# Optimization experiments

Measured on AMD Instinct MI355X. Metric: run time of the kernel, lower is better.

Reference implementation:

```python
"""Two-layer hybrid decoder trunk (interleaved + parallel token mixers, macaron SwiGLU, sandwich RMSNorm).

Layer 0 (even): x += 1/2 * post(SwiGLU_a(pre(x)))
                x += post(W_out [MLA(heads 0..7) || ConformerConv(groups 0..7)] (W_in pre(x)))
                x += 1/2 * post(SwiGLU_b(pre(x)))
Layer 1 (odd):  same macaron pair around a chunked causal gMLP spatial-gating unit (8 head groups).

Inputs:  x (BATCH, SEQ, D_MODEL) float32, positions (BATCH, SEQ) int32, plus parameters.
Output:  (BATCH, SEQ, D_MODEL).
"""
import jax, jax.numpy as jnp
from jax import lax

D_MODEL = 2048
BATCH = 16
SEQ = 2048
DEPTH = 2

N_EVEN = (DEPTH + 1) // 2
N_ODD = DEPTH // 2
D_FF = 5632
EPS = 1e-6
V_HEAD = 128
MLA_HEADS = (D_MODEL // 2) // V_HEAD
QK_NOPE = 128
QK_ROPE = 64
Q_LORA = 512
KV_LORA = 512
ROPE_THETA = 10000.0
Q_BLOCK = 128
CONV_CH = D_MODEL - MLA_HEADS * V_HEAD
CONV_GROUPS = 8
CONV_WIDTH = 31
GM_WIDTH = D_MODEL
GM_GROUPS = 8
CHUNK = 128
OFF_KV = Q_LORA
OFF_KR = Q_LORA + KV_LORA
OFF_CONV = Q_LORA + KV_LORA + QK_ROPE
IN_EVEN = OFF_CONV + 2 * CONV_CH


def rmsnorm(x, g):
    xf = x.astype(jnp.float32)
    y = xf * lax.rsqrt(jnp.mean(xf * xf, axis=-1, keepdims=True) + EPS)
    return (y * g.astype(jnp.float32)).astype(x.dtype)


def layernorm(x, g, b):
    xf = x.astype(jnp.float32)
    mu = jnp.mean(xf, axis=-1, keepdims=True)
    var = jnp.mean(jnp.square(xf - mu), axis=-1, keepdims=True)
    y = (xf - mu) * lax.rsqrt(var + EPS)
    return (y * g.astype(jnp.float32) + b.astype(jnp.float32)).astype(x.dtype)


def swiglu(x, w_gate, w_up, w_down):
    return (jax.nn.silu(x @ w_gate) * (x @ w_up)) @ w_down


def apply_rope(x, cos, sin):
    half = x.shape[-1] // 2
    x1, x2 = x[..., :half], x[..., half:]
    return jnp.concatenate([x1 * cos - x2 * sin, x2 * cos + x1 * sin], axis=-1)


def mla_attention(c_q, c_kv, k_rope, cos, sin, q_norm_g, kv_norm_g, w_uq, w_ukv):
    B, S, _ = c_q.shape
    q = (rmsnorm(c_q, q_norm_g) @ w_uq).reshape(B, S, MLA_HEADS, QK_NOPE + QK_ROPE)
    q_nope = q[..., :QK_NOPE]
    q_pe = apply_rope(q[..., QK_NOPE:], cos[:, :, None, :], sin[:, :, None, :])
    kv = (rmsnorm(c_kv, kv_norm_g) @ w_ukv).reshape(B, S, MLA_HEADS, QK_NOPE + V_HEAD)
    k_nope, v = kv[..., :QK_NOPE], kv[..., QK_NOPE:]
    k_pe = apply_rope(k_rope, cos, sin)
    scale = (QK_NOPE + QK_ROPE) ** -0.5
    n_blk = S // Q_BLOCK
    qn_b = q_nope.reshape(B, n_blk, Q_BLOCK, MLA_HEADS, QK_NOPE).transpose(1, 0, 2, 3, 4)
    qp_b = q_pe.reshape(B, n_blk, Q_BLOCK, MLA_HEADS, QK_ROPE).transpose(1, 0, 2, 3, 4)
    key_idx = jnp.arange(S)

    def block(args):
        qn, qp, i = args
        s = (jnp.einsum('bqhd,bkhd->bhqk', qn, k_nope)
             + jnp.einsum('bqhr,bkr->bhqk', qp, k_pe)).astype(jnp.float32) * scale
        q_idx = i * Q_BLOCK + jnp.arange(Q_BLOCK)
        s = jnp.where(key_idx[None, :] <= q_idx[:, None], s, -jnp.inf)
        p = jax.nn.softmax(s, axis=-1).astype(v.dtype)
        return jnp.einsum('bhqk,bkhd->bqhd', p, v)

    o = lax.map(block, (qn_b, qp_b, jnp.arange(n_blk)))
    return o.transpose(1, 0, 2, 3, 4).reshape(B, S, MLA_HEADS * V_HEAD)


def conformer_conv(h, conv_w, conv_b, norm_g, norm_b):
    B, S, _ = h.shape
    a, gate = h[..., :CONV_CH], h[..., CONV_CH:]
    z = a * jax.nn.sigmoid(gate)
    z = lax.conv_general_dilated(z, conv_w[:, None, :], window_strides=(1,),
                                 padding=[(CONV_WIDTH - 1, 0)],
                                 dimension_numbers=('NWC', 'WIO', 'NWC'),
                                 feature_group_count=CONV_CH) + conv_b
    gsz = CONV_CH // CONV_GROUPS
    z = layernorm(z.reshape(B, S, CONV_GROUPS, gsz),
                  norm_g.reshape(CONV_GROUPS, gsz), norm_b.reshape(CONV_GROUPS, gsz))
    return jax.nn.silu(z).reshape(B, S, CONV_CH)


def chunked_sgu(h, v_norm_g, v_norm_b, w_s, b_s):
    B, S, _ = h.shape
    z = jax.nn.gelu(h)
    u, v = z[..., :GM_WIDTH], z[..., GM_WIDTH:]
    v = layernorm(v, v_norm_g, v_norm_b)
    v = v.reshape(B, S // CHUNK, CHUNK, GM_GROUPS, GM_WIDTH // GM_GROUPS)
    w = w_s * jnp.tril(jnp.ones((CHUNK, CHUNK), w_s.dtype))[None]
    s = jnp.einsum('gts,bcsgd->bctgd', w, v) + b_s.T[None, None, :, :, None]
    return u * s.reshape(B, S, GM_WIDTH)


def setup_inputs(seed: int = 0) -> dict:
    key = jax.random.key(seed)
    ks = iter(jax.random.split(key, 48))
    f32 = jnp.float32

    def w(shape, fan_in):
        return jax.random.normal(next(ks), shape, f32) * fan_in ** -0.5

    def gain(shape):
        return 1.0 + 0.02 * jax.random.normal(next(ks), shape, f32)

    def small(shape):
        return 0.02 * jax.random.normal(next(ks), shape, f32)

    x = jax.random.normal(next(ks), (BATCH, SEQ, D_MODEL), f32)
    offs = jax.random.randint(next(ks), (BATCH, 1), 0, 4096, dtype=jnp.int32)
    positions = (offs + jnp.arange(SEQ, dtype=jnp.int32)[None, :]).astype(jnp.int32)
    return {
        "x": x,
        "positions": positions,
        "ffn_a_pre_g": gain((DEPTH, D_MODEL)),
        "ffn_a_post_g": gain((DEPTH, D_MODEL)),
        "ffn_a_w_gate": w((DEPTH, D_MODEL, D_FF), D_MODEL),
        "ffn_a_w_up": w((DEPTH, D_MODEL, D_FF), D_MODEL),
        "ffn_a_w_down": w((DEPTH, D_FF, D_MODEL), D_FF),
        "ffn_b_pre_g": gain((DEPTH, D_MODEL)),
        "ffn_b_post_g": gain((DEPTH, D_MODEL)),
        "ffn_b_w_gate": w((DEPTH, D_MODEL, D_FF), D_MODEL),
        "ffn_b_w_up": w((DEPTH, D_MODEL, D_FF), D_MODEL),
        "ffn_b_w_down": w((DEPTH, D_FF, D_MODEL), D_FF),
        "even_pre_g": gain((N_EVEN, D_MODEL)),
        "even_post_g": gain((N_EVEN, D_MODEL)),
        "even_w_in": w((N_EVEN, D_MODEL, IN_EVEN), D_MODEL),
        "even_q_norm_g": gain((N_EVEN, Q_LORA)),
        "even_kv_norm_g": gain((N_EVEN, KV_LORA)),
        "even_w_uq": w((N_EVEN, Q_LORA, MLA_HEADS * (QK_NOPE + QK_ROPE)), Q_LORA),
        "even_w_ukv": w((N_EVEN, KV_LORA, MLA_HEADS * (QK_NOPE + V_HEAD)), KV_LORA),
        "even_conv_w": w((N_EVEN, CONV_WIDTH, CONV_CH), CONV_WIDTH),
        "even_conv_b": small((N_EVEN, CONV_CH)),
        "even_conv_norm_g": gain((N_EVEN, CONV_CH)),
        "even_conv_norm_b": small((N_EVEN, CONV_CH)),
        "even_w_out": w((N_EVEN, D_MODEL, D_MODEL), D_MODEL),
        "odd_pre_g": gain((N_ODD, D_MODEL)),
        "odd_post_g": gain((N_ODD, D_MODEL)),
        "odd_w_in": w((N_ODD, D_MODEL, 2 * GM_WIDTH), D_MODEL),
        "odd_v_norm_g": gain((N_ODD, GM_WIDTH)),
        "odd_v_norm_b": small((N_ODD, GM_WIDTH)),
        "odd_w_s": w((N_ODD, GM_GROUPS, CHUNK, CHUNK), CHUNK),
        "odd_b_s": gain((N_ODD, GM_GROUPS, CHUNK)),
        "odd_w_out": w((N_ODD, GM_WIDTH, D_MODEL), GM_WIDTH),
    }


def reference(x, positions,
              ffn_a_pre_g, ffn_a_post_g, ffn_a_w_gate, ffn_a_w_up, ffn_a_w_down,
              ffn_b_pre_g, ffn_b_post_g, ffn_b_w_gate, ffn_b_w_up, ffn_b_w_down,
              even_pre_g, even_post_g, even_w_in, even_q_norm_g, even_kv_norm_g,
              even_w_uq, even_w_ukv, even_conv_w, even_conv_b, even_conv_norm_g,
              even_conv_norm_b, even_w_out,
              odd_pre_g, odd_post_g, odd_w_in, odd_v_norm_g, odd_v_norm_b,
              odd_w_s, odd_b_s, odd_w_out):
    inv_freq = ROPE_THETA ** (-jnp.arange(0, QK_ROPE, 2, dtype=jnp.float32) / QK_ROPE)
    ang = positions.astype(jnp.float32)[..., None] * inv_freq
    cos, sin = jnp.cos(ang).astype(x.dtype), jnp.sin(ang).astype(x.dtype)

    for l in range(DEPTH):
        h = rmsnorm(x, ffn_a_pre_g[l])
        x = x + 0.5 * rmsnorm(swiglu(h, ffn_a_w_gate[l], ffn_a_w_up[l], ffn_a_w_down[l]), ffn_a_post_g[l])
        if l % 2 == 0:
            i = l // 2
            h = rmsnorm(x, even_pre_g[i])
            p = h @ even_w_in[i]
            a = mla_attention(p[..., :OFF_KV], p[..., OFF_KV:OFF_KR], p[..., OFF_KR:OFF_CONV],
                              cos, sin, even_q_norm_g[i], even_kv_norm_g[i],
                              even_w_uq[i], even_w_ukv[i])
            c = conformer_conv(p[..., OFF_CONV:], even_conv_w[i], even_conv_b[i],
                               even_conv_norm_g[i], even_conv_norm_b[i])
            y = jnp.concatenate([a, c], axis=-1) @ even_w_out[i]
            x = x + rmsnorm(y, even_post_g[i])
        else:
            i = l // 2
            h = rmsnorm(x, odd_pre_g[i])
            y = chunked_sgu(h @ odd_w_in[i], odd_v_norm_g[i], odd_v_norm_b[i],
                            odd_w_s[i], odd_b_s[i]) @ odd_w_out[i]
            x = x + rmsnorm(y, odd_post_g[i])
        h = rmsnorm(x, ffn_b_pre_g[l])
        x = x + 0.5 * rmsnorm(swiglu(h, ffn_b_w_gate[l], ffn_b_w_up[l], ffn_b_w_down[l]), ffn_b_post_g[l])
    return x
```

## Files before the change

kernel.hip:

```cpp
#include <hip/hip_runtime.h>
#include <hip/hip_cooperative_groups.h>
#include <cstdio>
#include <cstdint>
#include <cmath>
#include <cstddef>
namespace cg = cooperative_groups;

#ifndef REPEAT_MASK
#define REPEAT_MASK 0
#endif
#ifndef BAR_TRIPLE
#define BAR_TRIPLE 0
#endif
#ifndef NORM_DUMMY
#define NORM_DUMMY 0
#endif
#ifndef PG8_SP2
#define PG8_SP2 1
#endif
#ifndef MK_DEBUG_MULTI
#define MK_DEBUG_MULTI 0
#endif

#define LAS __attribute__((address_space(3)))
typedef unsigned short bf16_t;
typedef short bf16x8 __attribute__((ext_vector_type(8)));
typedef float f32x4 __attribute__((ext_vector_type(4)));
typedef float f32x2 __attribute__((ext_vector_type(2)));
typedef unsigned u32x4 __attribute__((ext_vector_type(4)));
typedef unsigned u32x2 __attribute__((ext_vector_type(2)));

constexpr int M = 32768, D = 2048, FF = 5632, SEQ = 2048, NBATCH = 16;
constexpr int P_LD = 3328;
constexpr int OFF_CKV = 512, OFF_KR = 1024, OFF_CONV = 1088, OFF_GATE = 2112, OFF_KPE = 3136;
constexpr int QW = 1536;
constexpr float EPS = 1e-6f;
constexpr int NPHASE = 23;

constexpr size_t MiB = 1u << 20;
constexpr size_t WS_WGU = 1 * MiB;
constexpr size_t WS_WD = 177 * MiB;
constexpr size_t WS_WIN_E = 265 * MiB;
constexpr size_t WS_WUQ = 278 * MiB;
constexpr size_t WS_WUKV = 280 * MiB;
constexpr size_t WS_WOUT_E = 282 * MiB;
constexpr size_t WS_WIN_O = 290 * MiB;
constexpr size_t WS_WOUT_O = 306 * MiB;
constexpr size_t WS_CS = 314 * MiB;
constexpr size_t WS_H = 322 * MiB;
constexpr size_t WS_Y = 450 * MiB;
constexpr size_t WS_ACT = 578 * MiB;
constexpr size_t WS_END = 930 * MiB;
constexpr int LDS_BYTES = 147456;

__device__ __forceinline__ unsigned cvt_pk_bf16(float lo, float hi) { unsigned r; asm("v_cvt_pk_bf16_f32 %0, %1, %2" : "=v"(r) : "v"(lo), "v"(hi)); return r; }
__device__ __forceinline__ float bf_lo(unsigned u) { return __uint_as_float(u << 16); }
__device__ __forceinline__ float bf_hi(unsigned u) { return __uint_as_float(u & 0xffff0000u); }
__device__ __forceinline__ float wave_sum(float v) {
#pragma unroll
    for (int o = 1; o < 64; o <<= 1) v += __shfl_xor(v, o);
    return v;
}
__device__ __forceinline__ float fast_sigmoid(float x) { return __builtin_amdgcn_rcpf(1.0f + __builtin_amdgcn_exp2f(-1.4426950408889634f * x)); }
__device__ __forceinline__ float silu_f(float x) { return x * fast_sigmoid(x); }
__device__ __forceinline__ float gelu_tanh_f(float x) {
    const float y = 1.5957691216057308f * (x + 0.044715f * x * x * x);
    return x * fast_sigmoid(y);
}
#define LDS_WAIT() asm volatile("s_waitcnt lgkmcnt(0)" ::: "memory")

namespace pg8 {
constexpr int BM = 256, BK = 64, HALF = 128, HTB = HALF * BK * 2, STAGE_BYTES = 8 * HTB, NXCD = 8, WGM = 8;
__device__ __forceinline__ int lds_byte(int r, int c) { const int st = (r >> 4) * 2 + (c >> 5), rr = r & 15, cc = c & 31, ob = rr * 64 + cc * 2; return st * 1024 + (ob ^ (((ob >> 9) & 1) << 5)); }
__device__ __forceinline__ void stage_rc(int b, int& R, int& C) { const int st = b / 1024, sb = b % 1024, swz = sb ^ (((sb >> 9) & 1) << 5); R = (st >> 1) * 16 + swz / 64; C = (st & 1) * 32 + (swz % 64) / 2; }
__device__ __forceinline__ int perm32(int rho) { const int n = rho >> 4, i = rho & 15; return 8 * (i >> 2) + 4 * n + (i & 3); }

struct Unit { int pm, pn; };
struct Gemm { const bf16_t* A; const bf16_t* Bt; int M, N, K, lda, ldb; };

struct StaticOrder {
    int nM, nN, nwg, G, c;
    __device__ void init(int M_, int N_, int G_, int c_) { nM = M_ / BM; nN = N_ / BM; nwg = nM * nN; G = G_; c = c_; }
    __device__ bool next(int i, Unit& u) const {
        const long L = (long)i * G + c; if (L >= nwg) return false;
        int wgid = (int)L; { const int q = nwg / NXCD, r = nwg % NXCD, xcd = wgid % NXCD, off = wgid / NXCD; wgid = (xcd < r ? xcd * (q + 1) : r * (q + 1) + (xcd - r) * q) + off; }
        const int nig = WGM * nN, gid = wgid / nig, fm = gid * WGM, gsz = (nM - fm) < WGM ? (nM - fm) : WGM;
        u.pm = fm + ((wgid % nig) % gsz); u.pn = (wgid % nig) / gsz; return true;
    }
};


struct EpiSwiGLU {
    bf16_t* O; int ldc;
    __device__ __forceinline__ void operator()(const f32x4 (&acc)[2][2][4][2], const Unit& u, int wr, int wc, int fr, int fq) const {
        const int row0 = u.pm * BM + wr * 64 + fr, col0 = u.pn * HALF + wc * 32 + 8 * fq;
#pragma unroll
        for (int ai = 0; ai < 2; ++ai)
#pragma unroll
            for (int m = 0; m < 4; ++m) {
                bf16_t* rowp = O + (size_t)(row0 + ai * HALF + m * 16) * ldc + col0;
                f32x4 v0, v1;
// ... 38 lines not shown
};
struct EpiQRope {
    bf16_t* O; const float* cs; float qscale;
    __device__ __forceinline__ void operator()(const f32x4 (&acc)[2][2][4][2], const Unit& u, int wr, int wc, int fr, int fq) const {
        const int row0 = u.pm * BM + wr * 64 + fr, col0 = u.pn * BM + wc * 32 + 8 * fq;
#pragma unroll
        for (int ai = 0; ai < 2; ++ai)
#pragma unroll
            for (int m = 0; m < 4; ++m) {
                const int row = row0 + ai * HALF + m * 16;
                bf16_t* rowp = O + (size_t)row * QW + col0;
#pragma unroll
                for (int bj = 0; bj < 2; ++bj) {
                    f32x4 v0 = acc[ai][bj][m][0], v1 = acc[ai][bj][m][1];
                    const int cc = (col0 + bj * HALF) % 192;
                    if (cc >= 128) {
                        const int i0 = (cc - 128) >> 1;
                        const f32x4 c01 = *(const f32x4*)(cs + (size_t)row * 64 + i0 * 2), c23 = *(const f32x4*)(cs + (size_t)row * 64 + i0 * 2 + 4);
                        f32x4 r0, r1;
                        r0[0] = v0[0] * c01[0] - v0[1] * c01[1]; r0[1] = v0[1] * c01[0] + v0[0] * c01[1];
                        r0[2] = v0[2] * c01[2] - v0[3] * c01[3]; r0[3] = v0[3] * c01[2] + v0[2] * c01[3];
                        r1[0] = v1[0] * c23[0] - v1[1] * c23[1]; r1[1] = v1[1] * c23[0] + v1[0] * c23[1];
                        r1[2] = v1[2] * c23[2] - v1[3] * c23[3]; r1[3] = v1[3] * c23[2] + v1[2] * c23[3];
                        v0 = r0; v1 = r1;
                    }
                    v0 = v0 * qscale; v1 = v1 * qscale;
                    u32x4 w; w.x = cvt_pk_bf16(v0[0], v0[1]); w.y = cvt_pk_bf16(v0[2], v0[3]); w.z = cvt_pk_bf16(v1[0], v1[1]); w.w = cvt_pk_bf16(v1[2], v1[3]);
                    *(u32x4*)(rowp + bj * HALF) = w;
                }
                asm volatile("" ::: "memory");
            }
    }
};

struct EpiAny {
    int kind;
    bf16_t* O; int ldc; const float* cs; float qscale;
    __device__ __forceinline__ void operator()(const f32x4 (&acc)[2][2][4][2], const Unit& u, int wr, int wc, int fr, int fq) const {
        if (kind == 0) { EpiSwiGLU e{O, ldc}; e(acc, u, wr, wc, fr, fq); }
        else if (kind == 1) { EpiBf16<0> e{O, ldc}; e(acc, u, wr, wc, fr, fq); }
        else if (kind == 2) { EpiBf16<1> e{O, ldc}; e(acc, u, wr, wc, fr, fq); }
        else { EpiQRope e{O, cs, qscale}; e(acc, u, wr, wc, fr, fq); }
    }
};

template <class Epi>
__device__ __forceinline__ void gemm_phase(LAS unsigned char* lds, const Gemm g, const StaticOrder& S, const Epi& E, const int tid) {
    const int wid = __builtin_amdgcn_readfirstlane(tid >> 6), lane = tid & 63, wr = wid >> 2, wc = wid & 3, fr = lane & 15, fq = lane >> 4;
    const int K = g.K, nt = K / BK;
    unsigned voffA[2], voffB[2];
#pragma unroll
    for (int i = 0; i < 2; ++i) { int R, C; stage_rc(tid * 16 + i * 8192, R, C); const int Rb = (R & ~31) + perm32(R & 31);
        voffA[i] = (unsigned)(R * g.lda + C) * 2u; voffB[i] = (unsigned)(Rb * g.ldb + C) * 2u; }
    const size_t kstep = (size_t)(BK * 2);
    const size_t hstepA = (size_t)HALF * g.lda * 2, hstepB = (size_t)HALF * g.ldb * 2;
    const size_t tstepA = 2 * hstepA, tstepB = 2 * hstepB;
    const unsigned ldsw = (unsigned)wid * 1024u;
    const int aoff = lds_byte(wr * 64 + fr, fq * 8), boff = lds_byte(wc * 32 + fr, fq * 8);
#define PG8_SA(b, h) (((b) * 2 + (h)) * HTB)
#define PG8_SB(b, h) ((4 + (b) * 2 + (h)) * HTB)
#define PG8_STAGE(bufoff, gbase, voff) do { _Pragma("unroll") for (int _i = 0; _i < 2; ++_i) \
        __builtin_amdgcn_global_load_lds((const unsigned*)((const char*)(gbase) + (voff)[_i]), (LAS unsigned*)(lds + (bufoff) + ldsw + _i * 8192), 16, 0, 0); } while (0)
#define PG8_LDA(dst, b, h) do { _Pragma("unroll") for (int m = 0; m < 4; ++m) _Pragma("unroll") for (int k = 0; k < 2; ++k) dst[m][k] = *(const LAS bf16x8*)(lds + PG8_SA(b, h) + aoff + m * 2048 + k * 1024); } while (0)
#define PG8_LDB(dst, b, h) do { _Pragma("unroll") for (int n = 0; n < 2; ++n) _Pragma("unroll") for (int k = 0; k < 2; ++k) dst[n][k] = *(const LAS bf16x8*)(lds + PG8_SB(b, h) + boff + n * 2048 + k * 1024); } while (0)
#define PG8_MMA(ai, bj, At, Bt) do { __builtin_amdgcn_s_setprio(1); _Pragma("unroll") for (int m = 0; m < 4; ++m) _Pragma("unroll") for (int n = 0; n < 2; ++n) _Pragma("unroll") for (int k = 0; k < 2; ++k) \
        acc[ai][bj][m][n] = __builtin_amdgcn_mfma_f32_16x16x32_bf16(Bt[n][k], At[m][k], acc[ai][bj][m][n], 0, 0, 0); __builtin_amdgcn_s_setprio(0); } while (0)
#define PG8_WAIT_V(n) asm volatile("s_waitcnt vmcnt(" #n ")" ::: "memory")
#define PG8_WAIT_L(n) asm volatile("s_waitcnt lgkmcnt(" #n ")" ::: "memory")
#define PG8_BAR __builtin_amdgcn_s_barrier()
#define PG8_SCHED __builtin_amdgcn_sched_barrier(0)
    Unit cur, nxt; int ui = 0;
    if (!S.next(0, cur)) return;
    f32x4 acc[2][2][4][2];
#pragma unroll
    for (int a = 0; a < 2; ++a)
#pragma unroll
        for (int b = 0; b < 2; ++b)
#pragma unroll
            for (int m = 0; m < 4; ++m)
#pragma unroll
                for (int n = 0; n < 2; ++n) acc[a][b][m][n] = (f32x4){0.f, 0.f, 0.f, 0.f};
    bf16x8 At[4][2], B0[2][2], B1[2][2];
    const char* cA = (const char*)g.A + (size_t)cur.pm * tstepA; const char* cB = (const char*)g.Bt + (size_t)cur.pn * tstepB;
#if PG8_SP2
    PG8_STAGE(PG8_SB(0, 0), cB, voffB); PG8_STAGE(PG8_SB(0, 1), cB + hstepB, voffB); PG8_STAGE(PG8_SA(0, 0), cA, voffA); PG8_STAGE(PG8_SA(0, 1), cA + hstepA, voffA);
    if (wr == 1) PG8_BAR;
    PG8_WAIT_V(2); PG8_BAR;
    PG8_STAGE(PG8_SB(1, 0), cB + kstep, voffB); PG8_STAGE(PG8_SA(1, 0), cA + kstep, voffA); PG8_STAGE(PG8_SB(1, 1), cB + hstepB + kstep, voffB);
    PG8_WAIT_V(6); PG8_BAR;
#else
    PG8_STAGE(PG8_SB(0, 0), cB, voffB); PG8_STAGE(PG8_SA(0, 0), cA, voffA); PG8_STAGE(PG8_SB(0, 1), cB + hstepB, voffB); PG8_STAGE(PG8_SA(0, 1), cA + hstepA, voffA);
    if (wr == 1) PG8_BAR;
    PG8_WAIT_V(4); PG8_BAR;
    PG8_STAGE(PG8_SB(1, 0), cB + kstep, voffB); PG8_STAGE(PG8_SA(1, 0), cA + kstep, voffA); PG8_STAGE(PG8_SB(1, 1), cB + hstepB + kstep, voffB);
    PG8_WAIT_V(6); PG8_BAR;
#endif
    for (;;) {
        const bool has_next = S.next(ui + 1, nxt);
        const char* nA = has_next ? (const char*)g.A + (size_t)nxt.pm * tstepA : cA; const char* nB = has_next ? (const char*)g.Bt + (size_t)nxt.pn * tstepB : cB;
        for (int t = 0; t < nt; t += 2) {
            const bool last = (t == nt - 2);
            const char* a1 = cA + (size_t)(t + 1) * kstep;
            const char* a2 = last ? nA : cA + (size_t)(t + 2) * kstep; const char* b2 = last ? nB : cB + (size_t)(t + 2) * kstep;
            const char* a3 = a2 + kstep; const char* b3 = b2 + kstep;
#if PG8_SP2
            PG8_LDB(B0, 0, 0); PG8_LDB(B1, 0, 1); PG8_SCHED; PG8_LDA(At, 0, 0); PG8_STAGE(PG8_SA(1, 1), a1 + hstepA, voffA);
            PG8_WAIT_V(8); PG8_WAIT_L(0); PG8_BAR; PG8_MMA(0, 0, At, B0); PG8_MMA(0, 1, At, B1); PG8_BAR; PG8_SCHED;
            PG8_LDA(At, 0, 1); PG8_STAGE(PG8_SB(0, 0), b2, voffB); PG8_STAGE(PG8_SB(0, 1), b2 + hstepB, voffB); PG8_STAGE(PG8_SA(0, 0), a2, voffA);
            PG8_WAIT_V(8); PG8_WAIT_L(0); PG8_BAR; PG8_MMA(1, 0, At, B0); PG8_MMA(1, 1, At, B1); PG8_BAR; PG8_SCHED;
            PG8_LDB(B0, 1, 0); PG8_LDB(B1, 1, 1); PG8_SCHED; PG8_LDA(At, 1, 0); PG8_STAGE(PG8_SA(0, 1), a2 + hstepA, voffA);
            PG8_WAIT_V(8); PG8_WAIT_L(0); PG8_BAR; PG8_MMA(0, 0, At, B0); PG8_MMA(0, 1, At, B1); PG8_BAR; PG8_SCHED;
            PG8_LDA(At, 1, 1); PG8_STAGE(PG8_SB(1, 0), b3, voffB); PG8_STAGE(PG8_SB(1, 1), b3 + hstepB, voffB); PG8_STAGE(PG8_SA(1, 0), a3, voffA);
            PG8_WAIT_V(8); PG8_WAIT_L(0); PG8_BAR; PG8_MMA(1, 0, At, B0); PG8_MMA(1, 1, At, B1); PG8_BAR; PG8_SCHED;
#else
            PG8_LDB(B0, 0, 0); PG8_SCHED; PG8_LDA(At, 0, 0); PG8_STAGE(PG8_SA(1, 1), a1 + hstepA, voffA);
            PG8_WAIT_L(8); PG8_BAR; PG8_WAIT_L(0); PG8_MMA(0, 0, At, B0); PG8_BAR; PG8_SCHED;
            PG8_LDB(B1, 0, 1); PG8_STAGE(PG8_SB(0, 0), b2, voffB);
            PG8_BAR; PG8_WAIT_L(0); PG8_MMA(0, 1, At, B1); PG8_BAR;
            PG8_LDA(At, 0, 1); PG8_STAGE(PG8_SA(0, 0), a2, voffA);
            PG8_BAR; PG8_WAIT_L(0); PG8_MMA(1, 0, At, B0); PG8_BAR; PG8_SCHED;
            PG8_STAGE(PG8_SB(0, 1), b2 + hstepB, voffB);
            PG8_WAIT_V(6); PG8_BAR; PG8_MMA(1, 1, At, B1); PG8_BAR;
            PG8_LDB(B0, 1, 0); PG8_SCHED; PG8_LDA(At, 1, 0); PG8_STAGE(PG8_SA(0, 1), a2 + hstepA, voffA);
            PG8_WAIT_L(8); PG8_BAR; PG8_WAIT_L(0); PG8_MMA(0, 0, At, B0); PG8_BAR; PG8_SCHED;
            PG8_LDB(B1, 1, 1); PG8_STAGE(PG8_SB(1, 0), b3, voffB);
            PG8_BAR; PG8_WAIT_L(0); PG8_MMA(0, 1, At, B1); PG8_BAR;
            PG8_LDA(At, 1, 1); PG8_STAGE(PG8_SA(1, 0), a3, voffA);
            PG8_BAR; PG8_WAIT_L(0); PG8_MMA(1, 0, At, B0); PG8_BAR; PG8_SCHED;
            PG8_STAGE(PG8_SB(1, 1), b3 + hstepB, voffB);
            PG8_WAIT_V(6); PG8_BAR; PG8_MMA(1, 1, At, B1); PG8_BAR;
#endif
        }
        if (wr == 0) PG8_BAR;
        E(acc, cur, wr, wc, fr, fq);
        if (!has_next) break;
#pragma unroll
        for (int a = 0; a < 2; ++a)
#pragma unroll
            for (int b = 0; b < 2; ++b)
#pragma unroll
                for (int m = 0; m < 4; ++m)
#pragma unroll
                    for (int n = 0; n < 2; ++n) acc[a][b][m][n] = (f32x4){0.f, 0.f, 0.f, 0.f};
        cur = nxt; cA = nA; cB = nB; ++ui;
        if (wr == 1) PG8_BAR;
    }
    PG8_WAIT_V(0);
    PG8_BAR;
#undef PG8_SA
#undef PG8_SB
#undef PG8_STAGE
#undef PG8_LDA
#undef PG8_LDB
#undef PG8_MMA
#undef PG8_WAIT_V
#undef PG8_WAIT_L
#undef PG8_BAR
#undef PG8_SCHED
}
}

enum { MAP_PLAIN = 0, MAP_GU = 1, MAP_UQ = 2, MAP_UKV = 3 };
__device__ __forceinline__ int map_row(int mode, int n, int sel) {
    if (mode == MAP_GU) return (n >> 7) * 256 + (n & 127) + sel * 128;
    if (mode == MAP_UQ) { const int h = n / 192, c = n - h * 192; if (c < 128) return n; const int r = c - 128; return h * 192 + 128 + 2 * (r & 31) + (r >> 5); }
    if (mode == MAP_UKV) { const int h = n >> 8, c = n & 255; return (c < 128 ? 0 : 1024) + h * 128 + (c & 127); }
    return n;
}
__device__ __forceinline__ void transpose_item(const float* W, int K, int N, bf16_t* WT, int mode, int sel, LAS float* scr, int item, int lane) {
    const int nblk = N / 32, kb = item / nblk, nb = item - kb * nblk, k0 = 64 * kb, n0 = 32 * nb;
    const int l7 = lane & 7, l3 = lane >> 3;
#pragma unroll
    for (int i = 0; i < 8; ++i) {
        const int kk = l3 + 8 * i;
        const f32x4 v = *(const f32x4*)(W + (size_t)(k0 + kk) * N + n0 + l7 * 4);
        LAS float* s = scr + kk * 33 + l7 * 4;
        s[0] = v[0]; s[1] = v[1]; s[2] = v[2]; s[3] = v[3];
    }
    LDS_WAIT(); asm volatile("" ::: "memory");
#pragma unroll
    for (int j = 0; j < 4; ++j) {
        const int n = l3 + 8 * j; const LAS float* s = scr + (8 * l7) * 33 + n;
        u32x4 o; o.x = cvt_pk_bf16(s[0 * 33], s[1 * 33]); o.y = cvt_pk_bf16(s[2 * 33], s[3 * 33]); o.z = cvt_pk_bf16(s[4 * 33], s[5 * 33]); o.w = cvt_pk_bf16(s[6 * 33], s[7 * 33]);
        *(u32x4*)(WT + (size_t)map_row(mode, n0 + n, sel) * K + k0 + 8 * l7) = o;
    }
    LDS_WAIT(); asm volatile("" ::: "memory");
}

__device__ __forceinline__ void norm_init(const float* xin, const float* pre_g, bf16_t* XB, bf16_t* h, int gw, int NGW, int lane) {
    for (int m = gw; m < M; m += NGW) {
        const float* xr = xin + (size_t)m * D + lane * 4;
        f32x4 xv[8]; float ss = 0.f;
#pragma unroll
        for (int j = 0; j < 8; ++j) { xv[j] = *(const f32x4*)(xr + 256 * j); ss += (xv[j][0] * xv[j][0] + xv[j][1] * xv[j][1]) + (xv[j][2] * xv[j][2] + xv[j][3] * xv[j][3]); }
        const float rs = __builtin_amdgcn_rsqf(wave_sum(ss) * (1.0f / D) + EPS);
        bf16_t* xo = XB + (size_t)m * D + lane * 4; bf16_t* hr = h + (size_t)m * D + lane * 4;
#pragma unroll
        for (int j = 0; j < 8; ++j) { const f32x4 g = *(const f32x4*)(pre_g + lane * 4 + 256 * j); const f32x4 o = xv[j] * g * rs;
            u32x2 w; w.x = cvt_pk_bf16(xv[j][0], xv[j][1]); w.y = cvt_pk_bf16(xv[j][2], xv[j][3]); *(u32x2*)(xo + 256 * j) = w;
            u32x2 v; v.x = cvt_pk_bf16(o[0], o[1]); v.y = cvt_pk_bf16(o[2], o[3]); *(u32x2*)(hr + 256 * j) = v; }
    }
}
__device__ __forceinline__ void norm_phase(bf16_t* XB, const bf16_t* y, float scale, const float* post_g, const float* pre_g, bf16_t* h, float* fout, int gw, int NGW, int lane) {
    f32x4 gp[8], gq[8];
#pragma unroll
    for (int j = 0; j < 8; ++j) { gp[j] = *(const f32x4*)(post_g + lane * 4 + 256 * j); gq[j] = *(const f32x4*)(pre_g + lane * 4 + 256 * j); }
    u32x2 xn[8], yn[8];
    int m = gw;
    if (m < M) {
#pragma unroll
        for (int j = 0; j < 8; ++j) { xn[j] = *(const u32x2*)(XB + (size_t)m * D + lane * 4 + 256 * j); yn[j] = *(const u32x2*)(y + (size_t)m * D + lane * 4 + 256 * j); }
    }
    for (; m < M; m += NGW) {
        f32x4 xv[8], yv[8]; float ss = 0.f;
#pragma unroll
        for (int j = 0; j < 8; ++j) { xv[j] = (f32x4){bf_lo(xn[j].x), bf_hi(xn[j].x), bf_lo(xn[j].y), bf_hi(xn[j].y)}; yv[j] = (f32x4){bf_lo(yn[j].x), bf_hi(yn[j].x), bf_lo(yn[j].y), bf_hi(yn[j].y)};
            ss += (yv[j][0] * yv[j][0] + yv[j][1] * yv[j][1]) + (yv[j][2] * yv[j][2] + yv[j][3] * yv[j][3]); }
        const int m2 = m + NGW;
        if (m2 < M) {
#pragma unroll
            for (int j = 0; j < 8; ++j) { xn[j] = *(const u32x2*)(XB + (size_t)m2 * D + lane * 4 + 256 * j); yn[j] = *(const u32x2*)(y + (size_t)m2 * D + lane * 4 + 256 * j); }
        }
        const float rs = scale * __builtin_amdgcn_rsqf(wave_sum(ss) * (1.0f / D) + EPS);
        float s2 = 0.f;
#pragma unroll
        for (int j = 0; j < 8; ++j) { xv[j] = xv[j] + yv[j] * gp[j] * rs; s2 += (xv[j][0] * xv[j][0] + xv[j][1] * xv[j][1]) + (xv[j][2] * xv[j][2] + xv[j][3] * xv[j][3]); }
        if (fout) {
            float* fo = fout + (size_t)m * D + lane * 4;
#pragma unroll
            for (int j = 0; j < 8; ++j) *(f32x4*)(fo + 256 * j) = xv[j];
        } else {
            const float r2 = __builtin_amdgcn_rsqf(wave_sum(s2) * (1.0f / D) + EPS);
            bf16_t* xo = XB + (size_t)m * D + lane * 4; bf16_t* hr = h + (size_t)m * D + lane * 4;
#pragma unroll
            for (int j = 0; j < 8; ++j) { const f32x4 o = xv[j] * gq[j] * r2;
                u32x2 w; w.x = cvt_pk_bf16(xv[j][0], xv[j][1]); w.y = cvt_pk_bf16(xv[j][2], xv[j][3]); *(u32x2*)(xo + 256 * j) = w;
                u32x2 v; v.x = cvt_pk_bf16(o[0], o[1]); v.y = cvt_pk_bf16(o[2], o[3]); *(u32x2*)(hr + 256 * j) = v; }
        }
    }
}

__device__ __forceinline__ void prep_phase(bf16_t* P, const float* qg, const float* kvg, const float* cs, int gw, int NGW, int lane) {
    for (int m = gw; m < M; m += NGW) {
        bf16_t* pr = P + (size_t)m * P_LD;
#pragma unroll
        for (int part = 0; part < 2; ++part) {
            bf16_t* q = pr + part * 512 + lane * 8;
            const float* g = (part ? kvg : qg) + lane * 8;
            const u32x4 t = *(const u32x4*)q;
            float v[8] = {bf_lo(t.x), bf_hi(t.x), bf_lo(t.y), bf_hi(t.y), bf_lo(t.z), bf_hi(t.z), bf_lo(t.w), bf_hi(t.w)};
            float ss = 0.f;
#pragma unroll
            for (int e = 0; e < 8; ++e) ss += v[e] * v[e];
            const float rs = __builtin_amdgcn_rsqf(wave_sum(ss) * (1.0f / 512.0f) + EPS);
            const f32x4 g0 = *(const f32x4*)g, g1 = *(const f32x4*)(g + 4);
            u32x4 o; o.x = cvt_pk_bf16(v[0] * rs * g0[0], v[1] * rs * g0[1]); o.y = cvt_pk_bf16(v[2] * rs * g0[2], v[3] * rs * g0[3]);
            o.z = cvt_pk_bf16(v[4] * rs * g1[0], v[5] * rs * g1[1]); o.w = cvt_pk_bf16(v[6] * rs * g1[2], v[7] * rs * g1[3]);
            *(u32x4*)q = o;
        }
        if (lane < 32) {
            const float x1 = bf_lo((unsigned)pr[OFF_KR + lane]), x2 = bf_lo((unsigned)pr[OFF_KR + 32 + lane]);
            const f32x2 c = *(const f32x2*)(cs + (size_t)m * 64 + lane * 2);
            *(unsigned*)(pr + OFF_KPE + 2 * lane) = cvt_pk_bf16(x1 * c[0] - x2 * c[1], x2 * c[0] + x1 * c[1]);
        }
    }
}

__device__ __forceinline__ void conv_phase(LAS unsigned char* lds, const bf16_t* P, const float* cw, const float* cb, const float* ng, const float* nb, bf16_t* CAT, int bid, int G, const int tid) {
    LAS float* zs = (LAS float*)lds;
    LAS float* co = (LAS float*)(lds + 94 * 128 * 4);
    const int lane = tid & 63, w = tid >> 6;
    u32x4 ra[3], rg[3];
#define CONV_LOAD(uu) do { const int g_ = (uu) & 7, tt_ = ((uu) >> 3) & 31, b_ = (uu) >> 8; \
        _Pragma("unroll") for (int i = 0; i < 3; ++i) { const int ch = tid + 512 * i, r = ch >> 4, c8 = ch & 15, t = tt_ * 64 - 30 + r; \
            ra[i] = (u32x4){0u, 0u, 0u, 0u}; rg[i] = (u32x4){0u, 0u, 0u, 0u}; \
            if (ch < 94 * 16 && t >= 0) { const bf16_t* src = P + (size_t)(b_ * SEQ + t) * P_LD + g_ * 128 + c8 * 8; ra[i] = *(const u32x4*)(src + OFF_CONV); rg[i] = *(const u32x4*)(src + OFF_GATE); } } } while (0)
    if (bid < 4096) CONV_LOAD(bid);
// ... 280 lines not shown
}
__device__ __forceinline__ void xcd_barrier_complete(unsigned* bar, unsigned x, unsigned& nloc, unsigned& nx) {
    const unsigned G = gridDim.x * gridDim.y * gridDim.z;
    unsigned sum, cnt, mine, sp = 0u;
    for (;;) {
        sum = 0u; cnt = 0u; mine = 0u;
#pragma unroll
        for (unsigned j = 0; j < 16; ++j) { const unsigned c = xb_ld(&bar[XB_XCNT(j)]); sum += c; cnt += (c > 0u) ? 1u : 0u; mine = (j == x) ? c : mine; }
        if (sum == G) break;
        __builtin_amdgcn_s_sleep(1);
        if ((++sp & 255u) == 0u) { if (xb_ld(&bar[XB_TMO])) break; if (sp > XB_SPIN_CAP) { atomicAdd(&bar[XB_TMO], 1u); break; } }
    }
    nloc = mine > 0u ? mine : 1u; nx = cnt > 0u ? cnt : 1u;
}
__device__ __forceinline__ void xcd_barrier(const XcdBarrier& b) {
    asm volatile("s_waitcnt vmcnt(0)" ::: "memory");
    __syncthreads();
    if (threadIdx.x == 0) {
        unsigned* bar = b.bar;
        __builtin_amdgcn_s_waitcnt(0);
        unsigned nloc = b.st[0], nx = b.st[1];
        if (nloc == 0u) { xcd_barrier_complete(bar, b.x, nloc, nx); b.st[0] = nloc; b.st[1] = nx; }
        const unsigned old = xb_add(&bar[XB_XSUB(b.x)], 1u);
        const unsigned gen = old / nloc;
        if (old + 1u == (gen + 1u) * nloc) {
            __builtin_amdgcn_fence(__ATOMIC_RELEASE, "agent");
            asm volatile("s_waitcnt vmcnt(0)" ::: "memory");
            const unsigned og = xb_add(&bar[XB_TOP], 1u);
            const unsigned tg = og / nx;
            if (og + 1u == (tg + 1u) * nx) xb_add(&bar[XB_TOPGEN], 1u);
            else XB_SPIN(xb_ld(&bar[XB_TOPGEN]) == tg, bar);
            __builtin_amdgcn_fence(__ATOMIC_ACQUIRE, "agent");
            xb_add(&bar[XB_XGEN(b.x)], 1u);
            asm volatile("s_waitcnt vmcnt(0)" ::: "memory");
        } else {
            XB_SPIN(xb_ld(&bar[XB_XGEN(b.x)]) == gen, bar);
            __builtin_amdgcn_fence(__ATOMIC_ACQUIRE, "agent");
            asm volatile("s_waitcnt vmcnt(0)" ::: "memory");
        }
    }
    __syncthreads();
}

template <int OFF> __device__ __forceinline__ const void* karg_ptr() {
    const unsigned long long base = (unsigned long long)__builtin_amdgcn_kernarg_segment_ptr();
    unsigned long long r;
    asm volatile("s_load_dwordx2 %0, %1, %2\n\ts_waitcnt lgkmcnt(0)" : "=s"(r) : "s"(base), "n"(OFF) : "memory");
    return (const void*)r;
}
__device__ __forceinline__ const void* karg_ptr_dyn(int off) {
    const unsigned long long base = (unsigned long long)__builtin_amdgcn_kernarg_segment_ptr();
    unsigned long long r; const int o = __builtin_amdgcn_readfirstlane(off);
    asm volatile("s_load_dwordx2 %0, %1, %2\n\ts_waitcnt lgkmcnt(0)" : "=s"(r) : "s"(base), "s"(o) : "memory");
    return (const void*)r;
}
template <int OFF> __device__ __forceinline__ int karg_int() {
    const unsigned long long base = (unsigned long long)__builtin_amdgcn_kernarg_segment_ptr();
    int r;
    asm volatile("s_load_dword %0, %1, %2\n\ts_waitcnt lgkmcnt(0)" : "=s"(r) : "s"(base), "n"(OFF) : "memory");
    return r;
}
#define INP(k) ((const float*)karg_ptr<8 * (k)>())
#define KARG_OUT ((float*)karg_ptr<256>())
#define KARG_WS ((unsigned char*)karg_ptr<264>())

struct Params {
    const float* in[32];
    float* out; unsigned char* ws;
    float inv_freq[32];
    int ph_lo, ph_hi;
};

static_assert(offsetof(Params, out) == 256 && offsetof(Params, ws) == 264 && offsetof(Params, inv_freq) == 272 && offsetof(Params, ph_lo) == 400 && offsetof(Params, ph_hi) == 404 && sizeof(Params) == 408, "kernarg layout");
__global__ void __launch_bounds__(512, 2) mk_fwd(Params p) {
    extern __shared__ __attribute__((aligned(16))) unsigned char lds_raw[];
    LAS unsigned char* lds = (LAS unsigned char*)lds_raw;
    cg::grid_group grid = cg::this_grid();
    const float qscale = 0.07216878364870322f * 1.4426950408889634f;

    const int ph_lo = karg_int<400>(), ph_hi = karg_int<404>();
    volatile LAS unsigned* bst = (volatile LAS unsigned*)(lds + 131072 + 1024);
    if (threadIdx.x < 4) bst[threadIdx.x] = 0u;
    __syncthreads();
    const unsigned xcc_once = xb_xcc_id();
#define GRID_BAR() do { XcdBarrier b_; b_.bar = (unsigned*)KARG_WS; b_.x = xcc_once; b_.st = (volatile LAS unsigned*)(lds + 131072 + 1024); xcd_barrier(b_); } while (0)
    if (ph_hi - ph_lo > 1) {
        if (blockIdx.x == 0) {
            unsigned* bw = (unsigned*)KARG_WS;
            for (int i = threadIdx.x; i < XCD_BAR_WORDS; i += 512) __hip_atomic_store(bw + i, 0u, __ATOMIC_RELAXED, __HIP_MEMORY_SCOPE_AGENT);
            __threadfence();
        }
        grid.sync();
        if (threadIdx.x == 0) (void)xb_add(&((unsigned*)KARG_WS)[XB_XCNT(xcc_once)], 1u);
    }
    int rep = 0;
    for (int ph = ph_lo; ph < ph_hi;) {
        int tid = threadIdx.x, bid = blockIdx.x, G = gridDim.x;
        asm volatile("" : "+v"(tid)); asm volatile("" : "+s"(bid)); asm volatile("" : "+s"(G));
        const int lane = tid & 63, wave = __builtin_amdgcn_readfirstlane(tid >> 6);
        const int gw = bid * 8 + wave, NGW = G * 8;
        unsigned char* ws = KARG_WS;
        bf16_t* const XB = (bf16_t*)(ws + WS_H);
        bf16_t* const H = (bf16_t*)KARG_OUT;
        bf16_t* const Y = (bf16_t*)(ws + WS_Y);
        bf16_t* const ACT = (bf16_t*)(ws + WS_ACT);
        bf16_t* const Pb = ACT;
        bf16_t* const Qb = ACT + (size_t)M * P_LD;
        bf16_t* const KNb = Y;
        bf16_t* const VTb = Y + (size_t)M * 1024;
        bf16_t* const Ub = ACT;
        bf16_t* const VTo = ACT + (size_t)M * 2048;
        float* const CS = (float*)(ws + WS_CS);
        int type = 0, ab = 0, l = 0, sub = 0;
        switch (ph) {
            case 0: type = 0; break;
            case 1: type = 1; ab = 0; l = 0; break;
            case 2: type = 2; sub = 0; ab = 0; l = 0; break;
            case 3: type = 3; sub = 0; break;
            case 4: type = 2; sub = 1; break;
            case 5: type = 4; break;
            case 6: type = 5; break;
            case 7: type = 6; break;
            case 8: type = 2; sub = 2; break;
            case 9: type = 3; sub = 1; break;
            case 10: type = 1; ab = 1; l = 0; break;
            case 11: type = 2; sub = 0; ab = 1; l = 0; break;
            case 12: type = 3; sub = 2; break;
            case 13: type = 1; ab = 0; l = 1; break;
            case 14: type = 2; sub = 0; ab = 0; l = 1; break;
            case 15: type = 3; sub = 3; break;
            case 16: type = 7; break;
            case 17: type = 8; break;
            case 18: type = 2; sub = 3; break;
            case 19: type = 3; sub = 4; break;
            case 20: type = 1; ab = 1; l = 1; break;
            case 21: type = 2; sub = 0; ab = 1; l = 1; break;
            default: type = 3; sub = 5; break;
        }
        const int reps = ((REPEAT_MASK >> type) & 1) ? 2 : 1;
        if (type == 0) {
            LAS float* scr = (LAS float*)(lds + wave * 16384);
            constexpr int I_FFN = 5632, I_WIN_E = 32 * 98, I_UQ = 8 * 48, I_UKV = 8 * 64, I_SQ = 32 * 64, I_WIN_O = 32 * 128;
            constexpr int NITEMS = 12 * I_FFN + I_WIN_E + I_UQ + I_UKV + I_SQ + I_WIN_O + I_SQ;
            for (int it = gw; it < NITEMS; it += NGW) {
                int r = it;
                if (r < 12 * I_FFN) {
                    const int mi = r / I_FFN; r -= mi * I_FFN;
                    const int fab = mi / 6, rem = mi - fab * 6, fl = rem / 3, kind = rem - fl * 3;
                    const float* src = (const float*)karg_ptr_dyn(8 * (4 + fab * 5 + kind));
                    src += (size_t)fl * D * FF;
                    if (kind < 2) transpose_item(src, D, FF, (bf16_t*)(ws + WS_WGU + (size_t)(fab * 2 + fl) * 44 * MiB), MAP_GU, kind, scr, r, lane);
                    else transpose_item(src, FF, D, (bf16_t*)(ws + WS_WD + (size_t)(fab * 2 + fl) * 22 * MiB), MAP_PLAIN, 0, scr, r, lane);
                    continue;
                }
                r -= 12 * I_FFN;
                if (r < I_WIN_E) { transpose_item(INP(14), D, 3136, (bf16_t*)(ws + WS_WIN_E), MAP_PLAIN, 0, scr, r, lane); continue; } r -= I_WIN_E;
                if (r < I_UQ) { transpose_item(INP(17), 512, QW, (bf16_t*)(ws + WS_WUQ), MAP_UQ, 0, scr, r, lane); continue; } r -= I_UQ;
                if (r < I_UKV) { transpose_item(INP(18), 512, 2048, (bf16_t*)(ws + WS_WUKV), MAP_UKV, 0, scr, r, lane); continue; } r -= I_UKV;
                if (r < I_SQ) { transpose_item(INP(23), D, D, (bf16_t*)(ws + WS_WOUT_E), MAP_PLAIN, 0, scr, r, lane); continue; } r -= I_SQ;
                if (r < I_WIN_O) { transpose_item(INP(26), D, 4096, (bf16_t*)(ws + WS_WIN_O), MAP_PLAIN, 0, scr, r, lane); continue; } r -= I_WIN_O;
                transpose_item(INP(31), D, D, (bf16_t*)(ws + WS_WOUT_O), MAP_PLAIN, 0, scr, r, lane);
            }
            {
                u32x4* z = (u32x4*)(ws + WS_WIN_E + (size_t)3136 * D * 2);
                const int nz = 192 * D * 2 / 16;
                for (int i = bid * 512 + tid; i < nz; i += G * 512) z[i] = (u32x4){0u, 0u, 0u, 0u};
            }
            {
                const int* pos = (const int*)INP(1);
                for (int i = bid * 512 + tid; i < M * 32; i += G * 512) {
                    const int m = i >> 5, k = i & 31;
                    const float ang = (float)pos[m] * ((const float*)__builtin_amdgcn_kernarg_segment_ptr())[68 + k];
                    double rev = (double)ang * 0.15915494309189535; rev -= rint(rev);
                    const float rr = (float)(rev * 6.283185307179586);
                    *(f32x2*)(CS + (size_t)i * 2) = (f32x2){__cosf(rr), __sinf(rr)};
                }
            }
            norm_init(INP(0), INP(2), XB, H, gw, NGW, lane);
            __syncthreads();
        } else if (type == 1 || type == 2 || type == 5 || type == 7) {
            const int njobs = type == 5 ? 3 : type == 7 ? 2 : 1;
            for (int k = 0; k < njobs; ++k) {
                pg8::Gemm g; pg8::EpiAny E; E.cs = CS; E.qscale = qscale;
                if (type == 1) { g = pg8::Gemm{H, (const bf16_t*)(ws + WS_WGU + (size_t)(ab * 2 + l) * 44 * MiB), M, 2 * FF, D, D, D}; E.kind = 0; E.O = ACT; E.ldc = FF; }
                else if (type == 2) {
                    E.kind = 1;
                    if (sub == 0) { g = pg8::Gemm{ACT, (const bf16_t*)(ws + WS_WD + (size_t)(ab * 2 + l) * 22 * MiB), M, D, FF, FF, FF}; E.O = Y; E.ldc = D; }
                    else if (sub == 1) { g = pg8::Gemm{H, (const bf16_t*)(ws + WS_WIN_E), M, P_LD, D, D, D}; E.O = Pb; E.ldc = P_LD; }
                    else if (sub == 2) { g = pg8::Gemm{H, (const bf16_t*)(ws + WS_WOUT_E), M, D, D, D, D}; E.O = Y; E.ldc = D; }
                    else { g = pg8::Gemm{H, (const bf16_t*)(ws + WS_WOUT_O), M, D, D, D, D}; E.O = Y; E.ldc = D; }
                } else if (type == 5) {
                    if (k == 0) { g = pg8::Gemm{Pb, (const bf16_t*)(ws + WS_WUQ), M, QW, 512, P_LD, 512}; E.kind = 3; E.O = Qb; E.ldc = QW; }
                    else if (k == 1) { g = pg8::Gemm{Pb + OFF_CKV, (const bf16_t*)(ws + WS_WUKV), M, 1024, 512, P_LD, 512}; E.kind = 1; E.O = KNb; E.ldc = 1024; }
                    else { g = pg8::Gemm{(const bf16_t*)(ws + WS_WUKV) + (size_t)1024 * 512, Pb + OFF_CKV, 1024, M, 512, 512, P_LD}; E.kind = 1; E.O = VTb; E.ldc = M; }
                } else {
                    E.kind = 2;
                    if (k == 0) { g = pg8::Gemm{H, (const bf16_t*)(ws + WS_WIN_O), M, D, D, D, D}; E.O = Ub; E.ldc = D; }
                    else { g = pg8::Gemm{(const bf16_t*)(ws + WS_WIN_O) + (size_t)2048 * D, H, D, M, D, D, D}; E.O = VTo; E.ldc = M; }
                }
                pg8::StaticOrder S; S.init(g.M, g.N, G, bid);
                pg8::gemm_phase<pg8::EpiAny>(lds, g, S, E, tid);
            }
        } else if (type == 3) {
            float scale = 0.5f; const float* post; const float* pre; float* fout = nullptr;
            if (sub == 0) { post = INP(3); pre = INP(12); }
            else if (sub == 1) { scale = 1.0f; post = INP(13); pre = INP(7); }
            else if (sub == 2) { post = INP(8); pre = INP(2) + D; }
            else if (sub == 3) { post = INP(3) + D; pre = INP(24); }
            else if (sub == 4) { scale = 1.0f; post = INP(25); pre = INP(7) + D; }
            else { post = INP(8) + D; pre = INP(2); fout = KARG_OUT; }
            norm_phase(XB, Y, scale, post, pre, H, fout, gw, NGW, lane);
        } else if (type == 4) {
            if (rep == 0) prep_phase(Pb, INP(15), INP(16), CS, gw, NGW, lane);
            conv_phase(lds, Pb, INP(19), INP(20), INP(21), INP(22), H, bid, G, tid);
        } else if (type == 6) {
            attn_phase(lds, Qb, KNb, Pb, VTb, H, bid, G, tid);
        } else {
            sgu_phase(lds, Ub, VTo, INP(27), INP(28), INP(29), INP(30), H, bid, G, tid);
        }
        if (rep + 1 < reps) ++rep; else { rep = 0; ++ph; }
        if (ph < ph_hi) { GRID_BAR();
#if BAR_TRIPLE
            GRID_BAR(); GRID_BAR();
#endif
        }
    }
}

extern "C" void kernel_launch(void* const* d_in, const int* in_sizes, int n_in, void* d_out, int out_size, void* d_ws, size_t ws_size, hipStream_t stream) {
    static int grid = 0;
    if (grid == 0) {
        if (n_in != 32 || in_sizes[0] != M * D || out_size != M * D || ws_size < WS_END) {
            fprintf(stderr, "kernel_launch: unexpected problem (n_in %d, in0 %d, out %d, ws %zu need %zu); nothing launched\n", n_in, n_in > 0 ? in_sizes[0] : -1, out_size, ws_size, (size_t)WS_END);
            grid = -1; return;
        }
        int dev = 0, cus = 0, per_cu = 0;
        (void)hipGetDevice(&dev);
        (void)hipDeviceGetAttribute(&cus, hipDeviceAttributeMultiprocessorCount, dev);
        if (hipFuncSetAttribute((const void*)mk_fwd, hipFuncAttributeMaxDynamicSharedMemorySize, LDS_BYTES) != hipSuccess) { fprintf(stderr, "kernel_launch: hipFuncSetAttribute failed\n"); grid = -1; return; }
        if (hipOccupancyMaxActiveBlocksPerMultiprocessor(&per_cu, (const void*)mk_fwd, 512, LDS_BYTES) != hipSuccess || per_cu < 1) { fprintf(stderr, "kernel_launch: occupancy query says %d\n", per_cu); per_cu = 1; }
        (void)hipGetLastError();
        if (cus <= 0) cus = 256;
        grid = cus * per_cu;
    }
    if (grid < 0) return;
    Params p{};
    for (int i = 0; i < 32; ++i) p.in[i] = (const float*)d_in[i];
    p.out = (float*)d_out; p.ws = (unsigned char*)d_ws;
    for (int i = 0; i < 32; ++i) p.inv_freq[i] = powf(10000.0f, -(float)(2 * i) / 64.0f);
#if MK_DEBUG_MULTI
    for (int ph = 0; ph < NPHASE; ++ph) {
        p.ph_lo = ph; p.ph_hi = ph + 1;
        hipLaunchKernelGGL(mk_fwd, dim3(grid), dim3(512), LDS_BYTES, stream, p);
    }
#else
    p.ph_lo = 0; p.ph_hi = NPHASE;
    void* args[] = {&p};
    hipError_t e = hipLaunchCooperativeKernel((const void*)mk_fwd, dim3(grid), dim3(512), args, LDS_BYTES, stream);
    if (e != hipSuccess) fprintf(stderr, "kernel_launch: cooperative launch failed: %s (grid %d)\n", hipGetErrorString(e), grid);
#endif
}
```

Before: 10.54 ms.

## Prefetch norm rows, rework XCD barrier setup with host memset, drop SP2 toggle

Three unrelated changes. The PG8 GEMM loses its non-default #else schedule, so the default SP2 path is kept unchanged. norm_init now software-pipelines its row loads, prefetching the next row's fp32 data while reducing the current one, to hide global-load latency at the cost of extra registers. Grid-barrier initialisation moves from an in-kernel clear by block 0 to a host hipMemsetAsync of the workspace head plus an xcd_barrier_post helper. That helper is not shown, so the barrier's correctness depends on code outside this view, and the memset adds a small separate launch per call.

```diff
diff --git a/kernel.hip b/kernel.hip
--- a/kernel.hip
+++ b/kernel.hip
@@ -14,9 +14,6 @@
 #endif
 #ifndef NORM_DUMMY
 #define NORM_DUMMY 0
-#endif
-#ifndef PG8_SP2
-#define PG8_SP2 1
 #endif
 #ifndef MK_DEBUG_MULTI
 #define MK_DEBUG_MULTI 0
@@ -221,19 +218,11 @@
                 for (int n = 0; n < 2; ++n) acc[a][b][m][n] = (f32x4){0.f, 0.f, 0.f, 0.f};
     bf16x8 At[4][2], B0[2][2], B1[2][2];
     const char* cA = (const char*)g.A + (size_t)cur.pm * tstepA; const char* cB = (const char*)g.Bt + (size_t)cur.pn * tstepB;
-#if PG8_SP2
     PG8_STAGE(PG8_SB(0, 0), cB, voffB); PG8_STAGE(PG8_SB(0, 1), cB + hstepB, voffB); PG8_STAGE(PG8_SA(0, 0), cA, voffA); PG8_STAGE(PG8_SA(0, 1), cA + hstepA, voffA);
     if (wr == 1) PG8_BAR;
     PG8_WAIT_V(2); PG8_BAR;
     PG8_STAGE(PG8_SB(1, 0), cB + kstep, voffB); PG8_STAGE(PG8_SA(1, 0), cA + kstep, voffA); PG8_STAGE(PG8_SB(1, 1), cB + hstepB + kstep, voffB);
     PG8_WAIT_V(6); PG8_BAR;
-#else
-    PG8_STAGE(PG8_SB(0, 0), cB, voffB); PG8_STAGE(PG8_SA(0, 0), cA, voffA); PG8_STAGE(PG8_SB(0, 1), cB + hstepB, voffB); PG8_STAGE(PG8_SA(0, 1), cA + hstepA, voffA);
-    if (wr == 1) PG8_BAR;
-    PG8_WAIT_V(4); PG8_BAR;
-    PG8_STAGE(PG8_SB(1, 0), cB + kstep, voffB); PG8_STAGE(PG8_SA(1, 0), cA + kstep, voffA); PG8_STAGE(PG8_SB(1, 1), cB + hstepB + kstep, voffB);
-    PG8_WAIT_V(6); PG8_BAR;
-#endif
     for (;;) {
         const bool has_next = S.next(ui + 1, nxt);
         const char* nA = has_next ? (const char*)g.A + (size_t)nxt.pm * tstepA : cA; const char* nB = has_next ? (const char*)g.Bt + (size_t)nxt.pn * tstepB : cB;
@@ -242,7 +231,6 @@
             const char* a1 = cA + (size_t)(t + 1) * kstep;
             const char* a2 = last ? nA : cA + (size_t)(t + 2) * kstep; const char* b2 = last ? nB : cB + (size_t)(t + 2) * kstep;
             const char* a3 = a2 + kstep; const char* b3 = b2 + kstep;
-#if PG8_SP2
             PG8_LDB(B0, 0, 0); PG8_LDB(B1, 0, 1); PG8_SCHED; PG8_LDA(At, 0, 0); PG8_STAGE(PG8_SA(1, 1), a1 + hstepA, voffA);
             PG8_WAIT_V(8); PG8_WAIT_L(0); PG8_BAR; PG8_MMA(0, 0, At, B0); PG8_MMA(0, 1, At, B1); PG8_BAR; PG8_SCHED;
             PG8_LDA(At, 0, 1); PG8_STAGE(PG8_SB(0, 0), b2, voffB); PG8_STAGE(PG8_SB(0, 1), b2 + hstepB, voffB); PG8_STAGE(PG8_SA(0, 0), a2, voffA);
@@ -251,24 +239,6 @@
             PG8_WAIT_V(8); PG8_WAIT_L(0); PG8_BAR; PG8_MMA(0, 0, At, B0); PG8_MMA(0, 1, At, B1); PG8_BAR; PG8_SCHED;
             PG8_LDA(At, 1, 1); PG8_STAGE(PG8_SB(1, 0), b3, voffB); PG8_STAGE(PG8_SB(1, 1), b3 + hstepB, voffB); PG8_STAGE(PG8_SA(1, 0), a3, voffA);
             PG8_WAIT_V(8); PG8_WAIT_L(0); PG8_BAR; PG8_MMA(1, 0, At, B0); PG8_MMA(1, 1, At, B1); PG8_BAR; PG8_SCHED;
-#else
-            PG8_LDB(B0, 0, 0); PG8_SCHED; PG8_LDA(At, 0, 0); PG8_STAGE(PG8_SA(1, 1), a1 + hstepA, voffA);
-            PG8_WAIT_L(8); PG8_BAR; PG8_WAIT_L(0); PG8_MMA(0, 0, At, B0); PG8_BAR; PG8_SCHED;
-            PG8_LDB(B1, 0, 1); PG8_STAGE(PG8_SB(0, 0), b2, voffB);
-            PG8_BAR; PG8_WAIT_L(0); PG8_MMA(0, 1, At, B1); PG8_BAR;
-            PG8_LDA(At, 0, 1); PG8_STAGE(PG8_SA(0, 0), a2, voffA);
-            PG8_BAR; PG8_WAIT_L(0); PG8_MMA(1, 0, At, B0); PG8_BAR; PG8_SCHED;
-            PG8_STAGE(PG8_SB(0, 1), b2 + hstepB, voffB);
-            PG8_WAIT_V(6); PG8_BAR; PG8_MMA(1, 1, At, B1); PG8_BAR;
-            PG8_LDB(B0, 1, 0); PG8_SCHED; PG8_LDA(At, 1, 0); PG8_STAGE(PG8_SA(0, 1), a2 + hstepA, voffA);
-            PG8_WAIT_L(8); PG8_BAR; PG8_WAIT_L(0); PG8_MMA(0, 0, At, B0); PG8_BAR; PG8_SCHED;
-            PG8_LDB(B1, 1, 1); PG8_STAGE(PG8_SB(1, 0), b3, voffB);
-            PG8_BAR; PG8_WAIT_L(0); PG8_MMA(0, 1, At, B1); PG8_BAR;
-            PG8_LDA(At, 1, 1); PG8_STAGE(PG8_SA(1, 0), a3, voffA);
-            PG8_BAR; PG8_WAIT_L(0); PG8_MMA(1, 0, At, B0); PG8_BAR; PG8_SCHED;
-            PG8_STAGE(PG8_SB(1, 1), b3 + hstepB, voffB);
-            PG8_WAIT_V(6); PG8_BAR; PG8_MMA(1, 1, At, B1); PG8_BAR;
-#endif
         }
         if (wr == 0) PG8_BAR;
         E(acc, cur, wr, wc, fr, fq);
@@ -327,11 +297,21 @@
 }
 
 __device__ __forceinline__ void norm_init(const float* xin, const float* pre_g, bf16_t* XB, bf16_t* h, int gw, int NGW, int lane) {
-    for (int m = gw; m < M; m += NGW) {
-        const float* xr = xin + (size_t)m * D + lane * 4;
+    f32x4 xn[8];
+    int m = gw;
+    if (m < M) {
+#pragma unroll
+        for (int j = 0; j < 8; ++j) xn[j] = *(const f32x4*)(xin + (size_t)m * D + lane * 4 + 256 * j);
+    }
+    for (; m < M; m += NGW) {
         f32x4 xv[8]; float ss = 0.f;
 #pragma unroll
-        for (int j = 0; j < 8; ++j) { xv[j] = *(const f32x4*)(xr + 256 * j); ss += (xv[j][0] * xv[j][0] + xv[j][1] * xv[j][1]) + (xv[j][2] * xv[j][2] + xv[j][3] * xv[j][3]); }
+        for (int j = 0; j < 8; ++j) { xv[j] = xn[j]; ss += (xv[j][0] * xv[j][0] + xv[j][1] * xv[j][1]) + (xv[j][2] * xv[j][2] + xv[j][3] * xv[j][3]); }
+        const int m2 = m + NGW;
+        if (m2 < M) {
+#pragma unroll
+            for (int j = 0; j < 8; ++j) xn[j] = *(const f32x4*)(xin + (size_t)m2 * D + lane * 4 + 256 * j);
+        }
         const float rs = __builtin_amdgcn_rsqf(wave_sum(ss) * (1.0f / D) + EPS);
         bf16_t* xo = XB + (size_t)m * D + lane * 4; bf16_t* hr = h + (size_t)m * D + lane * 4;
 #pragma unroll
@@ -778,16 +758,10 @@
     volatile LAS unsigned* bst = (volatile LAS unsigned*)(lds + 131072 + 1024);
     if (threadIdx.x < 4) bst[threadIdx.x] = 0u;
     __syncthreads();
-    const unsigned xcc_once = xb_xcc_id();
-#define GRID_BAR() do { XcdBarrier b_; b_.bar = (unsigned*)KARG_WS; b_.x = xcc_once; b_.st = (volatile LAS unsigned*)(lds + 131072 + 1024); xcd_barrier(b_); } while (0)
+    XcdBarrier xbar; xbar.bar = (unsigned*)KARG_WS; xbar.x = 0; xbar.st = bst;
     if (ph_hi - ph_lo > 1) {
-        if (blockIdx.x == 0) {
-            unsigned* bw = (unsigned*)KARG_WS;
-            for (int i = threadIdx.x; i < XCD_BAR_WORDS; i += 512) __hip_atomic_store(bw + i, 0u, __ATOMIC_RELAXED, __HIP_MEMORY_SCOPE_AGENT);
-            __threadfence();
-        }
+        xbar = xcd_barrier_post((unsigned*)KARG_WS, bst);
         grid.sync();
-        if (threadIdx.x == 0) (void)xb_add(&((unsigned*)KARG_WS)[XB_XCNT(xcc_once)], 1u);
     }
     int rep = 0;
     for (int ph = ph_lo; ph < ph_hi;) {
@@ -915,9 +889,9 @@
             sgu_phase(lds, Ub, VTo, INP(27), INP(28), INP(29), INP(30), H, bid, G, tid);
         }
         if (rep + 1 < reps) ++rep; else { rep = 0; ++ph; }
-        if (ph < ph_hi) { GRID_BAR();
+        if (ph < ph_hi) { xcd_barrier(xbar);
 #if BAR_TRIPLE
-            GRID_BAR(); GRID_BAR();
+            xcd_barrier(xbar); xcd_barrier(xbar);
 #endif
         }
     }
@@ -940,6 +914,7 @@
         grid = cus * per_cu;
     }
     if (grid < 0) return;
+    if (hipMemsetAsync(d_ws, 0, 65536, stream) != hipSuccess) { fprintf(stderr, "kernel_launch: memset failed\n"); return; }
     Params p{};
     for (int i = 0; i < 32; ++i) p.in[i] = (const float*)d_in[i];
     p.out = (float*)d_out; p.ws = (unsigned char*)d_ws;
```

Result: no change. 10.51 ms (median of 2 runs) (-0.3%).
